# Kernel tuning notes

Hardware: AMD Instinct MI355X
Metric: run time of the kernel (lower is better)

The kernel has to match this reference:

```python
import math, functools
import numpy as np
import jax
import jax.numpy as jnp
from jax import lax

D_MODEL = 1024
BATCH = 2
SEQ = 8192
DEPTH = 2
DEC_BATCH = 128
DEC_SEQ = 4
PAST_LEN = 2048
PAGE_SIZE = 128

MIX_WIDTH = D_MODEL // 2
N_BRANCH = 3
NSA_HEADS = 8
NSA_HD = MIX_WIDTH // NSA_HEADS
NSA_KV = 2
NSA_GRP = NSA_HEADS // NSA_KV
CMP_LEN = 32
CMP_STRIDE = 16
CMP_HIDDEN = 64
SEL_LEN = 64
SEL_TOPK = 16
WINDOW = 512
Q_BLOCK = 128
FORCE_BONUS = 1000.0
GDN_HEADS = 4
GDN_HD = MIX_WIDTH // GDN_HEADS
CONV_W = 4
GDN_CHUNK = 64
RET_HEADS = 4
RET_HD = MIX_WIDTH // RET_HEADS
RET_CHUNK = 128
ROPE_BASE = 10000.0
D_FF = 4 * D_MODEL
PLE_DIM = 256
EPS = 1e-6
NEG = -1e30
IN_SIZES = (NSA_HEADS * NSA_HD, 6 * NSA_KV * NSA_HD, 3 * NSA_HEADS,
            3 * MIX_WIDTH, GDN_HEADS, GDN_HEADS, MIX_WIDTH,
            3 * MIX_WIDTH, MIX_WIDTH, N_BRANCH * D_MODEL)
IN_COLS = sum(IN_SIZES)


def rmsnorm(x, g):
    xf = x.astype(jnp.float32)
    y = xf * lax.rsqrt(jnp.mean(xf * xf, axis=-1, keepdims=True) + EPS)
    return (y * g.astype(jnp.float32)).astype(x.dtype)


def l2norm(x):
    return x * lax.rsqrt(jnp.sum(x * x, axis=-1, keepdims=True) + EPS)


def masked_softmax(s, mask):
    s = jnp.where(mask, s.astype(jnp.float32), NEG)
    return jax.nn.softmax(s, axis=-1) * jnp.any(mask, axis=-1, keepdims=True)


def to_chunks(x, c):
    b, t = x.shape[:2]
    x = x.reshape(b, t // c, c, *x.shape[2:])
    return jnp.swapaxes(jnp.moveaxis(x, 1, 0), 2, 3)


def from_chunks(x):
    x = jnp.moveaxis(jnp.swapaxes(x, 2, 3), 0, 1)
    return x.reshape(x.shape[0], -1, *x.shape[3:])


def rotary(x, pos):
    half = x.shape[-1] // 2
    inv = ROPE_BASE ** (-jnp.linspace(0.0, 1.0, half, dtype=jnp.float32))
    ang = pos.astype(jnp.float32)[:, None] * inv[None, :]
    cos = jnp.cos(ang)[None, :, None, :]
    sin = jnp.sin(ang)[None, :, None, :]
    xf = x.astype(jnp.float32)
    x1, x2 = xf[..., :half], xf[..., half:]
    return jnp.concatenate([x1 * cos - x2 * sin, x2 * cos + x1 * sin], axis=-1)


def compress(k, pe, w1, w2):
    b, t = k.shape[:2]
    nsub = t // CMP_STRIDE
    sub = k[:, :nsub * CMP_STRIDE].reshape(b, nsub, CMP_STRIDE, NSA_KV, NSA_HD)
    blocks = jnp.concatenate([sub[:, :-1], sub[:, 1:]], axis=2) + pe[:, None, :]
    flat = jnp.swapaxes(blocks, 2, 3).reshape(b, nsub - 1, NSA_KV, CMP_LEN * NSA_HD)
    return jax.nn.gelu(flat @ w1) @ w2


def nsa_core(q, q_pos, kc, vc, ks, vs, kw, vw, kw_pos, g):
    bsz, tq = q.shape[:2]
    scale = NSA_HD ** -0.5
    qg = q.reshape(bsz, tq, NSA_KV, NSA_GRP, NSA_HD)
    nc, ns = kc.shape[1], ks.shape[1]
    c_start = jnp.arange(nc) * CMP_STRIDE
    m_c = (c_start[None, :] + CMP_LEN - 1) <= q_pos[:, None]
    p_c = masked_softmax(jnp.einsum('btgjd,bngd->btgjn', qg, kc) * scale, m_c[None, :, None, None, :])
    o_c = jnp.einsum('btgjn,bngd->btgjd', p_c.astype(vc.dtype), vc)
    blk = jnp.arange(ns)
    overlap = ((c_start[:, None] < (blk[None, :] + 1) * SEL_LEN)
               & (blk[None, :] * SEL_LEN < c_start[:, None] + CMP_LEN)).astype(jnp.float32)
    imp = jnp.einsum('btgn,ns->btgs', jnp.sum(p_c, axis=3), overlap)
    valid = blk[None, :] * SEL_LEN <= q_pos[:, None]
    cur = q_pos[:, None] // SEL_LEN
    forced = (blk[None, :] == 0) | (blk[None, :] == cur) | (blk[None, :] == cur - 1)
    score = jnp.where(valid[None, :, None, :], imp + jnp.where(forced, FORCE_BONUS, 0.0)[None, :, None, :], NEG)
    _, idx = lax.top_k(score, min(SEL_TOPK, ns))
    sel_ok = jnp.take_along_axis(jnp.broadcast_to(valid[None, :, None, :], score.shape), idx, axis=-1)
    bi = jnp.arange(bsz)[:, None, None, None]
    gi = jnp.arange(NSA_KV)[None, None, :, None]
    kb = ks[bi, idx, :, gi, :]
    vb = vs[bi, idx, :, gi, :]
    kpos = idx[..., None] * SEL_LEN + jnp.arange(SEL_LEN)
    m_s = sel_ok[..., None] & (kpos <= q_pos[None, :, None, None, None])
    s_s = jnp.einsum('btgjd,btgkld->btgjkl', qg, kb) * scale
    p_s = masked_softmax(s_s.reshape(bsz, tq, NSA_KV, NSA_GRP, -1), m_s.reshape(bsz, tq, NSA_KV, 1, -1))
    o_s = jnp.einsum('btgjkl,btgkld->btgjd', p_s.reshape(s_s.shape).astype(vb.dtype), vb)
    m_w = ((kw_pos[None, :] <= q_pos[:, None]) & (kw_pos[None, :] > q_pos[:, None] - WINDOW)
           & (kw_pos[None, :] >= 0))
    p_w = masked_softmax(jnp.einsum('btgjd,bwgd->btgjw', qg, kw) * scale, m_w[None, :, None, None, :])
    o_w = jnp.einsum('btgjw,bwgd->btgjd', p_w.astype(vw.dtype), vw)
    gg = g.reshape(bsz, tq, NSA_KV, NSA_GRP, 3)
    o = gg[..., 0:1] * o_c + gg[..., 1:2] * o_s + gg[..., 2:3] * o_w
    return o.reshape(bsz, tq, NSA_HEADS * NSA_HD)


def nsa_prompt(q, kv, kvw, g, cmp_pe, cmp_w1, cmp_w2):
    bsz, t = q.shape[:2]
    kc = compress(kv[:, :, 0], cmp_pe[0], cmp_w1[0], cmp_w2[0])
    vc = compress(kv[:, :, 1], cmp_pe[1], cmp_w1[1], cmp_w2[1])
    ks = kv[:, :, 2].reshape(bsz, t // SEL_LEN, SEL_LEN, NSA_KV, NSA_HD)
    vs = kv[:, :, 3].reshape(bsz, t // SEL_LEN, SEL_LEN, NSA_KV, NSA_HD)
    win_pad = jnp.pad(kvw, ((0, 0), (WINDOW, 0), (0, 0), (0, 0), (0, 0)))
    span = WINDOW + Q_BLOCK

    def one_block(blk):
        s0 = blk * Q_BLOCK
        qb = lax.dynamic_slice_in_dim(q, s0, Q_BLOCK, axis=1)
        gb = lax.dynamic_slice_in_dim(g, s0, Q_BLOCK, axis=1)
        wb = lax.dynamic_slice_in_dim(win_pad, s0, span, axis=1)
        q_pos = s0 + jnp.arange(Q_BLOCK)
        kw_pos = s0 - WINDOW + jnp.arange(span)
        return nsa_core(qb, q_pos, kc, vc, ks, vs, wb[:, :, 0], wb[:, :, 1], kw_pos, gb)

    out = lax.map(one_block, jnp.arange(t // Q_BLOCK))
    out = jnp.moveaxis(out, 0, 1).reshape(bsz, t, NSA_HEADS * NSA_HD)
    return out, kv, kvw[:, t - min(WINDOW, t):]


def nsa_sample(q, kv, kvw, g, cache_kv, page_table, cache_win, cmp_pe, cmp_w1, cmp_w2):
    bsz, t = q.shape[:2]
    past = cache_kv[page_table].reshape(bsz, -1, 4, NSA_KV, NSA_HD).astype(kv.dtype)
    full = jnp.concatenate([past, kv], axis=1)
    tk = full.shape[1]
    kc = compress(full[:, :, 0], cmp_pe[0], cmp_w1[0], cmp_w2[0])
    vc = compress(full[:, :, 1], cmp_pe[1], cmp_w1[1], cmp_w2[1])
    ns = -(-tk // SEL_LEN)
    sel = jnp.pad(full[:, :, 2:4], ((0, 0), (0, ns * SEL_LEN - tk), (0, 0), (0, 0), (0, 0)))
    sel = sel.reshape(bsz, ns, SEL_LEN, 2, NSA_KV, NSA_HD)
    win = jnp.concatenate([cache_win.astype(kvw.dtype), kvw], axis=1)
    wk = cache_win.shape[1]
    kw_pos = PAST_LEN - wk + jnp.arange(wk + t)
    q_pos = PAST_LEN + jnp.arange(t)
    out = nsa_core(q, q_pos, kc, vc, sel[:, :, :, 0], sel[:, :, :, 1], win[:, :, 0], win[:, :, 1], kw_pos, g)
    return out, kv, win[:, win.shape[1] - min(WINDOW, tk):]


def causal_conv(x, prev, w):
    t = x.shape[1]
    xp = jnp.concatenate([prev.astype(x.dtype), x], axis=1)
    y = sum(xp[:, j:j + t] * w[j] for j in range(CONV_W))
    return y, xp[:, t:]


def gated_delta(q, k, v, beta, g, s0):
    c = GDN_CHUNK if q.shape[1] % GDN_CHUNK == 0 else q.shape[1]
    incl = jnp.tril(jnp.ones((c, c), bool))
    strict = jnp.tril(jnp.ones((c, c), bool), -1)
    eye = jnp.eye(c, dtype=jnp.float32)

    def step(s, inp):
        qc, kc, vc, bc, gc = inp
        gcum = jnp.cumsum(gc, axis=-1)
        diff = gcum[..., :, None] - gcum[..., None, :]
        decay = jnp.where(incl, jnp.exp(jnp.where(incl, diff, 0.0)), 0.0)
        a = jnp.where(strict, jnp.einsum('bhik,bhjk->bhij', kc, kc) * decay * bc[..., :, None], 0.0)
        rhs = jnp.concatenate([vc * bc[..., None], kc * (bc * jnp.exp(gcum))[..., None]], axis=-1)
        sol = lax.linalg.triangular_solve(eye + a, rhs, left_side=True, lower=True, unit_diagonal=True)
        u, w = sol[..., :GDN_HD], sol[..., GDN_HD:]
        v_new = u - jnp.einsum('bhik,bhkv->bhiv', w, s)
        qk = jnp.einsum('bhik,bhjk->bhij', qc, kc) * decay
        o = (jnp.einsum('bhik,bhkv->bhiv', qc * jnp.exp(gcum)[..., None], s)
             + jnp.einsum('bhij,bhjv->bhiv', qk, v_new))
        glast = gcum[..., -1:]
        s = s * jnp.exp(glast)[..., None] + jnp.einsum('bhjk,bhjv->bhkv', kc * jnp.exp(glast - gcum)[..., None], v_new)
        return s, o

    s, o = lax.scan(step, s0, tuple(to_chunks(a_, c) for a_ in (q, k, v, beta, g)))
    return from_chunks(o), s


def gdn_branch(qkv, a_in, b_in, z, conv_prev, s0, conv_w, a_log, dt_bias, norm_g):
    bsz, t, _ = qkv.shape
    y, conv_state = causal_conv(qkv, conv_prev, conv_w)
    y = jax.nn.silu(y).astype(jnp.float32)
    q, k, v = jnp.split(y, 3, axis=-1)
    shp = (bsz, t, GDN_HEADS, GDN_HD)
    q = l2norm(q.reshape(shp)) * (GDN_HD ** -0.5)
    k = l2norm(k.reshape(shp))
    v = v.reshape(shp)
    beta = jax.nn.sigmoid(b_in.astype(jnp.float32))
    g = -jnp.exp(a_log.astype(jnp.float32)) * jax.nn.softplus(a_in.astype(jnp.float32) + dt_bias.astype(jnp.float32))
    o, s = gated_delta(q, k, v, beta, g, s0.astype(jnp.float32))
    o = rmsnorm(o, norm_g) * jax.nn.silu(z.astype(jnp.float32).reshape(shp))
    return o.reshape(bsz, t, MIX_WIDTH).astype(qkv.dtype), conv_state, s


def retention(qkv, gate, pos, s0):
# ... rest of the reference not shown
```

## Files before the change

kernel.hip:

```cpp
#include <hip/hip_runtime.h>
#include <cstdio>
#include <cstdint>
namespace pg8 {
#define PG8_LAS __attribute__((address_space(3)))
typedef unsigned short bf16_t;
typedef short bf16x8 __attribute__((ext_vector_type(8)));
typedef float f32x4 __attribute__((ext_vector_type(4)));
typedef unsigned u32x4 __attribute__((ext_vector_type(4)));
constexpr int BM = 256, BK = 64, HALF = 128, HTB = HALF * BK * 2  , STAGE_BYTES = 8 * HTB, NXCD = 8, WGM = 8;

__host__ __device__ __forceinline__ int lds_byte(int r, int c) { const int st = (r >> 4) * 2 + (c >> 5), rr = r & 15, cc = c & 31, ob = rr * 64 + cc * 2; return st * 1024 + (ob ^ (((ob >> 9) & 1) << 5)); }
__host__ __device__ __forceinline__ void stage_rc(int b, int& R, int& C) { const int st = b / 1024, sb = b % 1024, swz = sb ^ (((sb >> 9) & 1) << 5); R = (st >> 1) * 16 + swz / 64; C = (st & 1) * 32 + (swz % 64) / 2; }
__host__ __device__ __forceinline__ int perm32(int rho) { const int n = rho >> 4, i = rho & 15; return 8 * (i >> 2) + 4 * n + (i & 3); }

struct Unit { int pm, pn; };
struct Gemm { const bf16_t* A; const bf16_t* Bt; int M, N, K; int lda, ldb; int a_shift, a_off; };

struct StaticOrder {
    int nM, nN, nwg, G, c;
    __host__ __device__ void init(int M, int N, int G_, int c_) { nM = M / BM; nN = N / BM; nwg = nM * nN; G = G_; c = c_; }
    __host__ __device__ bool next(int i, Unit& u) const {
        const long L = (long)i * G + c; if (L >= nwg) return false;
        int wgid = (int)L; { const int q = nwg / NXCD, r = nwg % NXCD, xcd = wgid % NXCD, off = wgid / NXCD; wgid = (xcd < r ? xcd * (q + 1) : r * (q + 1) + (xcd - r) * q) + off; }
        const int nig = WGM * nN, gid = wgid / nig, fm = gid * WGM, gsz = (nM - fm) < WGM ? (nM - fm) : WGM;
// ... 228 lines not shown
            }
    }
};
struct EpiRes {
    static constexpr bool PERM = true, AFTER_DRAIN = false;
    float* XR; bf16* XG; const float* gvec; float* SS; float* T; int mode;
    DI void operator()(const f32x4 (&acc)[2][2][4][2], const Unit& u, int wr, int wc, int fr, int fq) const {
        asm volatile("" : "+v"(fr), "+v"(fq), "+s"(wr), "+s"(wc));
#pragma unroll
        for (int ai = 0; ai < 2; ++ai)
#pragma unroll
            for (int m = 0; m < 4; ++m) {
                const int row = u.pm * 256 + ai * 128 + wr * 64 + m * 16 + fr;
                float ssq = 0.f;
#pragma unroll
                for (int bj = 0; bj < 2; ++bj) {
                    const int col = u.pn * 256 + bj * 128 + wc * 32 + 8 * fq;
                    const size_t o = (size_t)row * DM + col;
                    f32x4 a0 = acc[ai][bj][m][0], a1 = acc[ai][bj][m][1];
                    if (mode == 1) { *(f32x4*)(T + o) = a0; *(f32x4*)(T + o + 4) = a1; continue; }
                    f32x4 x0 = *(const f32x4*)(XR + o), x1 = *(const f32x4*)(XR + o + 4);
                    if (mode == 2) { const f32x4 t0 = *(const f32x4*)(T + o), t1 = *(const f32x4*)(T + o + 4);
#pragma unroll
                        for (int e = 0; e < 4; ++e) { a0[e] = t0[e] * sigmoidf_(a0[e]); a1[e] = t1[e] * sigmoidf_(a1[e]); } }
                    x0 += a0; x1 += a1;
                    *(f32x4*)(XR + o) = x0; *(f32x4*)(XR + o + 4) = x1;
                    ssq += (x0[0] * x0[0] + x0[1] * x0[1]) + (x0[2] * x0[2] + x0[3] * x0[3]) + (x1[0] * x1[0] + x1[1] * x1[1]) + (x1[2] * x1[2] + x1[3] * x1[3]);
                    if (XG) { if (gvec) { const f32x4 g0 = *(const f32x4*)(gvec + col), g1 = *(const f32x4*)(gvec + col + 4); x0 *= g0; x1 *= g1; }
                        *(v4u*)(XG + o) = pack8(x0, x1); }
                }
                if (SS) { ssq += shx<16>(ssq, fr + 16 * fq); ssq += shx<32>(ssq, fr + 16 * fq); if (fq == 0) SS[(size_t)row * 16 + u.pn * 4 + wc] = ssq; }
                asm volatile("" ::: "memory");
            }
    }
};
struct EpiUp {
    static constexpr bool PERM = true, AFTER_DRAIN = false;
    bf16* H; const float* SS;
    DI void operator()(const f32x4 (&acc)[2][2][4][2], const Unit& u, int wr, int wc, int fr, int fq) const {
        asm volatile("" : "+v"(fr), "+v"(fq), "+s"(wr), "+s"(wc));
#pragma unroll
        for (int ai = 0; ai < 2; ++ai)
#pragma unroll
            for (int m = 0; m < 4; ++m) {
                const int row = u.pm * 256 + ai * 128 + wr * 64 + m * 16 + fr;
                const float rstd = row_rstd(SS, row, fq, fr + 16 * fq);
#pragma unroll
                for (int bj = 0; bj < 2; ++bj) {
                    const int col = u.pn * 256 + bj * 128 + wc * 32 + 8 * fq;
                    f32x4 v0 = acc[ai][bj][m][0] * rstd, v1 = acc[ai][bj][m][1] * rstd;
#pragma unroll
                    for (int e = 0; e < 4; ++e) { const float a = fmaxf(v0[e], 0.f), b = fmaxf(v1[e], 0.f); v0[e] = a * a; v1[e] = b * b; }
                    *(v4u*)(H + (size_t)row * DFF + col) = pack8(v0, v1);
                }
                asm volatile("" ::: "memory");
            }
    }
};
}
constexpr size_t al256(size_t x) { return (x + 255) & ~(size_t)255; }
constexpr size_t WS_CTL = 0, CTL_ZERO_BYTES = 1u << 20;
constexpr size_t SZ_WIN = (size_t)LDZ * DM * 2, SZ_WBR = (size_t)3072 * 512 * 2, SZ_WO3 = (size_t)DM * 3072 * 2, SZ_WUP = (size_t)DFF * DM * 2, SZ_WDN = (size_t)DM * DFF * 2,
                 SZ_WPL = (size_t)DM * PLE * 2, SZ_WPG = (size_t)DM * DM * 2, SZ_W1T = (size_t)2 * 64 * 2048 * 2, SZ_W2T = (size_t)2 * 64 * 64 * 2;
constexpr size_t WS_WIN = CTL_ZERO_BYTES, WS_WBR = WS_WIN + 2 * SZ_WIN, WS_WO3 = WS_WBR + 2 * SZ_WBR, WS_WUP = WS_WO3 + 2 * SZ_WO3, WS_WDN = WS_WUP + 2 * SZ_WUP,
                 WS_WPL = WS_WDN + 2 * SZ_WDN, WS_WPG = WS_WPL + 2 * SZ_WPL, WS_W1T = WS_WPG + 2 * SZ_WPG, WS_W2T = WS_W1T + 2 * SZ_W1T, WS_ROT = al256(WS_W2T + 2 * SZ_W2T);
constexpr size_t WS_P16 = WS_ROT + (size_t)TP * 64 * 8;
constexpr size_t WS_XR = WS_P16 + (size_t)2 * MROWS * PLE * 2;
constexpr size_t WS_XGA = WS_XR + (size_t)MROWS * DM * 4, WS_XGB = WS_XGA + (size_t)MROWS * DM * 2, WS_XGC = WS_XGB + (size_t)MROWS * DM * 2;
constexpr size_t WS_SSA = WS_XGC + (size_t)MROWS * DM * 2, WS_SSB = WS_SSA + (size_t)MROWS * 64;
constexpr size_t WS_Z = WS_SSB + (size_t)MROWS * 64, WS_ZS = WS_Z + (size_t)MROWS * LDZ * 2;
constexpr size_t WS_MIX = WS_ZS + (size_t)MROWS * 128, WS_GATED = WS_MIX + (size_t)MROWS * 1536 * 2, WS_HMID = WS_GATED + (size_t)MROWS * 3072 * 2;
constexpr size_t WS_TPLE = WS_HMID + (size_t)MROWS * DFF * 2;
constexpr size_t WS_KC = WS_TPLE + (size_t)MROWS * DM * 4;
constexpr size_t WS_KCS = WS_KC + (size_t)2 * 2 * 512 * 2 * 64 * 2;
constexpr int GREC = 73984;
constexpr size_t WS_GREC = WS_KCS + (size_t)2 * 128 * 128 * 2 * 64 * 2;
constexpr size_t WS_OGDN = WS_GREC + (size_t)1024 * GREC;
constexpr size_t WS_RKV = WS_OGDN + (size_t)MROWS * 512 * 4;
constexpr size_t WS_RST = WS_RKV + (size_t)512 * 16384 * 4;
constexpr size_t WS_QR = WS_RST + (size_t)512 * 16384 * 2, WS_KR = WS_QR + (size_t)MP * 512 * 2;
constexpr size_t WS_END = WS_KR + (size_t)MP * 512 * 2;
static_assert(WS_W1T % 256 == 0 && WS_Z % 256 == 0 && WS_GREC % 256 == 0 && WS_RKV % 256 == 0 && WS_KC % 256 == 0 && WS_XR % 256 == 0, "ws alignment");

constexpr int CW_TMO = 0, CW_BAR = 4096;
constexpr int NWAVES = 8, NTHREADS = 512;
constexpr int RING_BYTES = 147456, LDSCTL_OFF = RING_BYTES, MISC_OFF = LDSCTL_OFF + 320, LDS_BYTES = RING_BYTES + 1024;

#define RLX_AGENT __ATOMIC_RELAXED, __HIP_MEMORY_SCOPE_AGENT
#define LDS_WAIT() asm volatile("s_waitcnt lgkmcnt(0)" ::: "memory")
#define VM_WAIT() asm volatile("s_waitcnt vmcnt(0)" ::: "memory")
#define XB_TMO      128
#define XB_XCNT(j)  (256  + 64 * (j))
#define XB_XSUB(j)  (1280 + 64 * (j))
#define XB_XGEN(j)  (2304 + 64 * (j))
#define XB_TOP      3328
#define XB_TOPGEN   3392
#define XCD_BAR_WORDS 3456
#define XB_SPIN_CAP (1u << 18)

__device__ __forceinline__ unsigned xb_ld(unsigned* p)              { return __hip_atomic_load(p, __ATOMIC_RELAXED, __HIP_MEMORY_SCOPE_AGENT); }
__device__ __forceinline__ unsigned xb_add(unsigned* p, unsigned v) { return __hip_atomic_fetch_add(p, v, __ATOMIC_RELAXED, __HIP_MEMORY_SCOPE_AGENT); }
__device__ __forceinline__ unsigned xb_xcc_id() { return (unsigned)__builtin_amdgcn_s_getreg((3 << 11) | 20) & 0xFu; }
#define XB_SPIN(cond, bar) do { unsigned _sp = 0; while (cond) { __builtin_amdgcn_s_sleep(1); \
    if ((++_sp & 255u) == 0u) { if (xb_ld(&(bar)[XB_TMO])) break; if (_sp > XB_SPIN_CAP) { atomicAdd(&(bar)[XB_TMO], 1u); break; } } } } while (0)

struct XcdBarrier {
    unsigned* bar; unsigned x;
    volatile LAS unsigned* st;
};

__device__ __forceinline__ XcdBarrier xcd_barrier_post(unsigned* bar, volatile LAS unsigned* st, bool t0) {
    XcdBarrier b; b.bar = bar; b.x = xb_xcc_id(); b.st = st;
    if (t0) (void)xb_add(&bar[XB_XCNT(b.x)], 1u);
    return b;
}
__device__ __forceinline__ void xcd_barrier_complete(unsigned* bar, unsigned x, unsigned& nloc, unsigned& nx) {
    const unsigned G = gridDim.x * gridDim.y * gridDim.z;
    unsigned sum, cnt, mine, sp = 0u;
    for (;;) {
        sum = 0u; cnt = 0u; mine = 0u;
#pragma unroll
        for (unsigned j = 0; j < 16; ++j) { const unsigned c = xb_ld(&bar[XB_XCNT(j)]); sum += c; cnt += (c > 0u) ? 1u : 0u; mine = (j == x) ? c : mine; }
        if (sum == G) break;
        __builtin_amdgcn_s_sleep(1);
        if ((++sp & 255u) == 0u) { if (xb_ld(&bar[XB_TMO])) break; if (sp > XB_SPIN_CAP) { atomicAdd(&bar[XB_TMO], 1u); break; } }
    }
    nloc = mine > 0u ? mine : 1u; nx = cnt > 0u ? cnt : 1u;
}

__device__ __forceinline__ void xcd_barrier(const XcdBarrier& b, bool t0) {
    asm volatile("s_waitcnt vmcnt(0)" ::: "memory");
    __syncthreads();
    if (t0) {
        unsigned* bar = b.bar;
        __builtin_amdgcn_s_waitcnt(0);
        unsigned nloc = b.st[0], nx = b.st[1];
        if (nloc == 0u) { xcd_barrier_complete(bar, b.x, nloc, nx); b.st[0] = nloc; b.st[1] = nx; }
        const unsigned old = xb_add(&bar[XB_XSUB(b.x)], 1u);
        const unsigned gen = old / nloc;
        if (old + 1u == (gen + 1u) * nloc) {
            __builtin_amdgcn_fence(__ATOMIC_RELEASE, "agent");
            asm volatile("s_waitcnt vmcnt(0)" ::: "memory");
            const unsigned og = xb_add(&bar[XB_TOP], 1u);
            const unsigned tg = og / nx;
            if (og + 1u == (tg + 1u) * nx) xb_add(&bar[XB_TOPGEN], 1u);
            else XB_SPIN(xb_ld(&bar[XB_TOPGEN]) == tg, bar);
            __builtin_amdgcn_fence(__ATOMIC_ACQUIRE, "agent");
            xb_add(&bar[XB_XGEN(b.x)], 1u);
            asm volatile("s_waitcnt vmcnt(0)" ::: "memory");
        } else {
            XB_SPIN(xb_ld(&bar[XB_XGEN(b.x)]) == gen, bar);
            __builtin_amdgcn_fence(__ATOMIC_ACQUIRE, "agent");
            asm volatile("s_waitcnt vmcnt(0)" ::: "memory");
        }
    }
    __syncthreads();
}
typedef const void* const __attribute__((address_space(4)))* kargp_t;
DI const float* KIN(int i) { const float* p = (const float*)((kargp_t)__builtin_amdgcn_kernarg_segment_ptr())[i]; asm volatile("" : "+s"(p)); return p; }
DI float* KOUT() { float* p = (float*)((kargp_t)__builtin_amdgcn_kernarg_segment_ptr())[27]; asm volatile("" : "+s"(p)); return p; }
DI unsigned char* KWS() { unsigned char* p = (unsigned char*)((kargp_t)__builtin_amdgcn_kernarg_segment_ptr())[28]; asm volatile("" : "+s"(p)); return p; }
struct Frame {
    LAS unsigned char* lds;
    gu32* ctl;
    int tid, lane, wave, G, bid;
};
DI bf16x8 ld_frag_g(const bf16* p) { return __builtin_bit_cast(bf16x8, *(const v4u*)p); }
// ... 391 lines not shown
#pragma unroll
            for (int j = 0; j < 4; ++j) dst[j * 128 + d] = siluf_(w[0] * xp[j] + w[1] * xp[j + 1] + w[2] * xp[j + 2] + w[3] * xp[j + 3]);
        }
        __syncthreads();
        {
            LAS float* vp = (wave < 4 ? Lq : Lk) + (wave & 3) * 128;
            const float a = vp[2 * lane], b = vp[2 * lane + 1];
            const float scl = rsqrtf(wave_sum(a * a + b * b, lane) + EPS) * (wave < 4 ? 0.08838834764831845f : 1.f);
            vp[2 * lane] = a * scl; vp[2 * lane + 1] = b * scl;
        }
        if (tid < 4) {
            const float ga = ZS[(size_t)(r0 + tid) * 32 + 24 + h], gb = ZS[(size_t)(r0 + tid) * 32 + 28 + h];
            sc[tid] = __expf(-__expf(KIN(16)[layer * 4 + h]) * softplusf_(ga + KIN(17)[layer * 4 + h])); sc[4 + tid] = sigmoidf_(gb);
        }
        __syncthreads();
        const float* Sin = KIN(5) + ((size_t)((layer * 128 + s) * 4 + h) * 128 + 32 * part) * 128 + dv;
#pragma unroll
        for (int i = 0; i < 32; ++i) S[i] = Sin[(size_t)i * 128];
#pragma unroll
        for (int j = 0; j < 4; ++j) {
            const float a = sc[j], beta = sc[4 + j];
            float p = 0.f;
#pragma unroll
            for (int i = 0; i < 32; ++i) { S[i] *= a; p += Lk[j * 128 + 32 * part + i] * S[i]; }
            red[part * 128 + dv] = p;
            __syncthreads();
            const float delta = beta * (Lv[j * 128 + dv] - ((red[dv] + red[128 + dv]) + (red[256 + dv] + red[384 + dv])));
            __syncthreads();
            float o = 0.f;
#pragma unroll
            for (int i = 0; i < 32; ++i) { S[i] += Lk[j * 128 + 32 * part + i] * delta; o += Lq[j * 128 + 32 * part + i] * S[i]; }
            red[part * 128 + dv] = o;
            __syncthreads();
            if (part == 0) Lo[j * 128 + dv] = (red[dv] + red[128 + dv]) + (red[256 + dv] + red[384 + dv]);
            __syncthreads();
        }
        float* Sout = KOUT() + O_GSS + ((size_t)((layer * 128 + s) * 4 + h) * 128 + 32 * part) * 128 + dv;
#pragma unroll
        for (int i = 0; i < 32; ++i) Sout[(size_t)i * 128] = S[i];
        ((float*)(ws + WS_OGDN))[(size_t)(r0 + part) * 512 + h * 128 + dv] = Lo[part * 128 + dv];
    } else {
        const f32x2* ROT = (const f32x2*)(ws + WS_ROT);
        if (tid < 384) {
            const int pr = tid >> 7, d = tid & 127;
#pragma unroll
            for (int j = 0; j < 4; ++j) {
                const bf16* zp = Z + (size_t)(r0 + j) * LDZ + ZC_RQKV + pr * 512 + h * 128;
                float v = bf2f(zp[d]);
                if (pr < 2) { const f32x2 cs = ROT[(size_t)(2048 + j) * 64 + (d & 63)]; const float o = bf2f(zp[d ^ 64]);
                    v = (d < 64) ? v * cs.x - o * cs.y : v * cs.x + o * cs.y; if (pr == 1) v *= 0.08838834764831845f; }
                (pr == 0 ? Lq : pr == 1 ? Lk : Lv)[j * 128 + d] = v;
            }
        }
        __syncthreads();
        const float gam = __expf(ret_lg(h));
        const float* Sin = KIN(6) + ((size_t)((layer * 128 + s) * 4 + h) * 128 + 32 * part) * 128 + dv;
#pragma unroll
        for (int i = 0; i < 32; ++i) S[i] = Sin[(size_t)i * 128];
#pragma unroll
        for (int j = 0; j < 4; ++j) {
            const float vv = Lv[j * 128 + dv];
            float o = 0.f;
#pragma unroll
            for (int i = 0; i < 32; ++i) { S[i] = S[i] * gam + Lk[j * 128 + 32 * part + i] * vv; o += Lq[j * 128 + 32 * part + i] * S[i]; }
            red[part * 128 + dv] = o;
            __syncthreads();
            if (part == 0) Lo[j * 128 + dv] = (red[dv] + red[128 + dv]) + (red[256 + dv] + red[384 + dv]);
            __syncthreads();
        }
        float* Sout = KOUT() + O_RSS + ((size_t)((layer * 128 + s) * 4 + h) * 128 + 32 * part) * 128 + dv;
#pragma unroll
        for (int i = 0; i < 32; ++i) Sout[(size_t)i * 128] = S[i];
        if (wave < 4) {
            const int j = wave; const float a = Lo[j * 128 + 2 * lane], b = Lo[j * 128 + 2 * lane + 1];
            const float scl = rsqrtf(wave_sum(a * a + b * b, lane) * (1.f / 128.f) + EPS);
            const bf16* gp = Z + (size_t)(r0 + j) * LDZ + ZC_RG + h * 128 + 2 * lane;
            *(unsigned*)((bf16*)(ws + WS_MIX) + (size_t)(r0 + j) * 1536 + 1024 + h * 128 + 2 * lane) = pk2(a * scl * siluf_(bf2f(gp[0])), b * scl * siluf_(bf2f(gp[1])));
        }
    }
    __syncthreads();
}

DI void gdn_scan_chain(Frame& F, int layer, int bh) {
    const int tid = F.tid, lane = F.lane, wave = F.wave, quad = lane >> 4, rl = lane & 15;
    unsigned char* ws = KWS();
    const unsigned char* recb = ws + WS_GREC + (size_t)bh * 128 * GREC;
    LAS unsigned char* L = F.lds;
    constexpr int L_WP = 0, L_QP = 17408, L_KT = 34816, L_UT = 53248, L_QK = 71680;
    f32x4 S[8];
#pragma unroll
    for (int i = 0; i < 8; ++i) S[i] = (f32x4){0.f, 0.f, 0.f, 0.f};
    v4u pf[9]; float egl;
#pragma unroll
    for (int k = 0; k < 9; ++k) pf[k] = *(const v4u*)(recb + (size_t)(tid + 512 * k) * 16);
    egl = *(const float*)(recb + 73728);
    float* OG = (float*)(ws + WS_OGDN);
    const int b = bh >> 2, h = bh & 3;
    for (int c = 0; c < 128; ++c) {
        __syncthreads();
#pragma unroll
        for (int k = 0; k < 9; ++k) {
            const int o = tid * 16 + (k & 1) * 8192;
            const int reg = k >> 1;
            int dst;
            if (reg < 2) dst = (reg == 0 ? L_WP : L_QP) + (o >> 8) * 272 + (o & 255);
            else dst = (reg == 2 ? L_KT : reg == 3 ? L_UT : L_QK) + (o >> 7) * 144 + (o & 127);
            *(LAS v4u*)(L + dst) = pf[k];
        }
        const float eg = egl;
        __syncthreads();
        if (c + 1 < 128) {
            const unsigned char* rn = recb + (size_t)(c + 1) * GREC;
#pragma unroll
            for (int k = 0; k < 9; ++k) pf[k] = *(const v4u*)(rn + (size_t)(tid + 512 * k) * 16);
            egl = *(const float*)(rn + 73728);
        }
        bf16x8 Sb[4];
#pragma unroll
        for (int s = 0; s < 4; ++s) Sb[s] = pack_frag(S[2 * s], S[2 * s + 1]);
        f32x4 vn[4], O[4];
#pragma unroll
        for (int rt = 0; rt < 4; ++rt) {
            f32x4 wsacc = (f32x4){0.f, 0.f, 0.f, 0.f}, o = wsacc;
#pragma unroll
            for (int s = 0; s < 4; ++s) {
                wsacc = mfma16(ld_frag_l(L + L_WP + (16 * rt + rl) * 272 + (32 * s + 8 * quad) * 2), Sb[s], wsacc);
                o = mfma16(ld_frag_l(L + L_QP + (16 * rt + rl) * 272 + (32 * s + 8 * quad) * 2), Sb[s], o);
            }
            const v2u uw = *(const LAS v2u*)(L + L_UT + (16 * wave + rl) * 144 + (16 * rt + 4 * quad) * 2);
            vn[rt][0] = lo_bf(uw.x) - wsacc[0]; vn[rt][1] = hi_bf(uw.x) - wsacc[1]; vn[rt][2] = lo_bf(uw.y) - wsacc[2]; vn[rt][3] = hi_bf(uw.y) - wsacc[3];
            O[rt] = o;
        }
        bf16x8 Vb[2]; Vb[0] = pack_frag(vn[0], vn[1]); Vb[1] = pack_frag(vn[2], vn[3]);
#pragma unroll
        for (int rt = 0; rt < 4; ++rt) {
#pragma unroll
            for (int s2 = 0; s2 < 2; ++s2) O[rt] = mfma16(ld_frag_l(L + L_QK + (16 * rt + rl) * 144 + (32 * s2 + 8 * quad) * 2), Vb[s2], O[rt]);
            const size_t row = (size_t)b * TP + 64 * c + 16 * rt + 4 * quad;
#pragma unroll
            for (int i = 0; i < 4; ++i) OG[(row + i) * 512 + h * 128 + 16 * wave + rl] = O[rt][i];
        }
#pragma unroll
        for (int kt = 0; kt < 8; ++kt) {
            f32x4 a = S[kt] * eg;
#pragma unroll
            for (int s2 = 0; s2 < 2; ++s2) a = mfma16(ld_frag_l(L + L_KT + (16 * kt + rl) * 144 + (32 * s2 + 8 * quad) * 2), Vb[s2], a);
            S[kt] = a;
        }
    }
    float* So = KOUT() + O_GSP + (size_t)(layer * 8 + bh) * 16384;
#pragma unroll
    for (int kt = 0; kt < 8; ++kt)
#pragma unroll
        for (int i = 0; i < 4; ++i) So[(size_t)(16 * kt + 4 * quad + i) * 128 + 16 * wave + rl] = S[kt][i];
    __syncthreads();
}
DI void ret_scan_part(Frame& F, int layer, int r) {
    const int tid = F.tid, bh = r >> 2, dv = tid & 127, dk0 = ((r & 3) * 4 + (tid >> 7)) * 8, h = bh & 3;
    unsigned char* ws = KWS();
    const float* RKV = (const float*)(ws + WS_RKV) + (size_t)bh * 64 * 16384;
    bf16* RST = (bf16*)(ws + WS_RST) + (size_t)bh * 64 * 16384;
    const float cdec = __expf(128.f * ret_lg(h));
    float S[8];
#pragma unroll
    for (int i = 0; i < 8; ++i) S[i] = 0.f;
#pragma unroll 4
    for (int c = 0; c < 64; ++c) {
        v4u w; w.x = pk2(S[0], S[1]); w.y = pk2(S[2], S[3]); w.z = pk2(S[4], S[5]); w.w = pk2(S[6], S[7]);
        *(v4u*)(RST + (size_t)c * 16384 + dv * 128 + dk0) = w;
#pragma unroll
        for (int i = 0; i < 8; ++i) S[i] = S[i] * cdec + RKV[(size_t)c * 16384 + (dk0 + i) * 128 + dv];
    }
    float* So = KOUT() + O_RSP + (size_t)(layer * 8 + bh) * 16384;
#pragma unroll
    for (int i = 0; i < 8; ++i) So[(size_t)(dk0 + i) * 128 + dv] = S[i];
}
constexpr float SM_C = 0.125f * 1.4426950408889634f;
struct AttnState { float m, l; f32x4 O[4]; };
DI void attn_reset(AttnState& st) { st.m = -1e30f; st.l = 0.f;
#pragma unroll
    for (int i = 0; i < 4; ++i) st.O[i] = (f32x4){0.f, 0.f, 0.f, 0.f}; }
DI void qk_tile(const LAS unsigned char* Kt, const bf16x8 (&qf)[2], f32x4 (&s)[4], int rl, int quad) {
#pragma unroll
    for (int kt = 0; kt < 4; ++kt) { f32x4 a = (f32x4){0.f, 0.f, 0.f, 0.f};
#pragma unroll
        for (int kk = 0; kk < 2; ++kk) a = mfma16(ld_frag_l(Kt + (16 * kt + rl) * 144 + kk * 64 + quad * 16), qf[kk], a);
        s[kt] = a; }
}
template <class Mask> DI void attn_step(const LAS unsigned char* Kt, const LAS unsigned char* VT, const bf16x8 (&qf)[2], AttnState& st, const Mask& ok, int rl, int quad) {
    f32x4 s[4]; qk_tile(Kt, qf, s, rl, quad);
    float mx = -3e38f;
#pragma unroll
    for (int kt = 0; kt < 4; ++kt)
#pragma unroll
        for (int i = 0; i < 4; ++i) if (ok(16 * kt + 4 * quad + i)) mx = fmaxf(mx, s[kt][i]);
    const int lane = rl + 16 * quad;
    mx = fmaxf(mx, shx<16>(mx, lane)); mx = fmaxf(mx, shx<32>(mx, lane));
    const float mn = fmaxf(st.m, mx);
    const float alpha = exp2f((st.m - mn) * SM_C);
    float ls = 0.f;
#pragma unroll
    for (int kt = 0; kt < 4; ++kt)
#pragma unroll
        for (int i = 0; i < 4; ++i) { const float p = ok(16 * kt + 4 * quad + i) ? exp2f((s[kt][i] - mn) * SM_C) : 0.f; s[kt][i] = p; ls += p; }
    ls += shx<16>(ls, lane); ls += shx<32>(ls, lane);
    st.l = st.l * alpha + ls; st.m = mn;
#pragma unroll
    for (int dt = 0; dt < 4; ++dt) st.O[dt] *= alpha;
#pragma unroll
    for (int ii = 0; ii < 2; ++ii) {
        const bf16x8 pb = pack_frag(s[2 * ii], s[2 * ii + 1]);
#pragma unroll
        for (int dt = 0; dt < 4; ++dt) {
            const LAS unsigned char* vp = VT + (16 * dt + rl) * 144 + (32 * ii + 4 * quad) * 2;
            st.O[dt] = mfma16(mk_frag(*(const LAS v2u*)vp, *(const LAS v2u*)(vp + 32)), pb, st.O[dt]);
        }
    }
}
DI void attn_accum(f32x4 (&Of)[4], const AttnState& st, float gate) {
    const float sc = st.l > 0.f ? gate / st.l : 0.f;
#pragma unroll
    for (int dt = 0; dt < 4; ++dt) Of[dt] += st.O[dt] * sc;
}
DI void vt_write(LAS unsigned char* VT, int d0, int key, const v4u w) {
    LAS unsigned char* d = VT + d0 * 144 + key * 2;
    *(LAS bf16*)(d) = (bf16)(w.x & 0xffff); *(LAS bf16*)(d + 144) = (bf16)(w.x >> 16); *(LAS bf16*)(d + 2 * 144) = (bf16)(w.y & 0xffff); *(LAS bf16*)(d + 3 * 144) = (bf16)(w.y >> 16);
    *(LAS bf16*)(d + 4 * 144) = (bf16)(w.z & 0xffff); *(LAS bf16*)(d + 5 * 144) = (bf16)(w.z >> 16); *(LAS bf16*)(d + 6 * 144) = (bf16)(w.w & 0xffff); *(LAS bf16*)(d + 7 * 144) = (bf16)(w.w >> 16);
}
DI void stage_wg(LAS unsigned char* Kt, LAS unsigned char* VT, const bf16* kb, const bf16* vb, size_t stride, int tid, bool do_v) {
    const int key = tid >> 3, ch = tid & 7;
    *(LAS v4u*)(Kt + key * 144 + ch * 16) = *(const v4u*)(kb + key * stride + ch * 8);
    if (do_v) vt_write(VT, ch * 8, key, *(const v4u*)(vb + key * stride + ch * 8));
}
DI int top16(float v0, float v1, int lane) {
    int sel = 0;
#pragma unroll 1
    for (int r = 0; r < 16; ++r) {
        float bv; int bi;
        if (v0 >= v1) { bv = v0; bi = lane; } else { bv = v1; bi = lane + 64; }
#define T16_STEP(M) { const float ov = shx<M>(bv, lane); const int oi = shxi<M>(bi, lane); const bool take = (ov > bv) || (ov == bv && oi < bi); bv = take ? ov : bv; bi = take ? oi : bi; }
        T16_STEP(32) T16_STEP(16) T16_STEP(8) T16_STEP(4) T16_STEP(2) T16_STEP(1)
// ... 446 lines not shown
#ifndef PH_B0c
#define PH_B0c 1
#endif
#ifndef PH_B0d
#define PH_B0d 1
#endif
#ifndef PH_SCAN
#define PH_SCAN 1
#endif
#ifndef PH_RSCAN
#define PH_RSCAN 1
#endif
#ifndef PH_NSAP
#define PH_NSAP 1
#endif
#ifndef PH_NSAS
#define PH_NSAS 1
#endif
#ifndef PH_B2
#define PH_B2 1
#endif
#ifndef PH_C
#define PH_C 1
#endif
#ifndef PH_D
#define PH_D 1
#endif
#ifndef PH_E
#define PH_E 1
#endif
#ifndef PH_F
#define PH_F 1
#endif
#ifndef PH_G1
#define PH_G1 1
#endif
#ifndef PH_G2
#define PH_G2 1
#endif
struct Args { const void* in[27]; float* out; unsigned char* ws; };
__global__ void __launch_bounds__(NTHREADS, 2) mk_fwd(Args args) {
    extern __shared__ __attribute__((aligned(16))) unsigned char lds_raw[];
    Frame F;
    F.lds = (LAS unsigned char*)lds_raw;
    F.wave = __builtin_amdgcn_readfirstlane((int)threadIdx.x >> 6); F.lane = 0; F.tid = 0;
    F.G = gridDim.x; F.bid = blockIdx.x;
    F.ctl = (gu32*)(KWS() + WS_CTL);
    { const Frame Fp = fresh(F); for (int u = Fp.tid; u < (LDS_BYTES - LDSCTL_OFF) / 4; u += NTHREADS) ((LAS unsigned*)(F.lds + LDSCTL_OFF))[u] = 0u;
      __syncthreads();
      (void)xcd_barrier_post((unsigned*)(F.ctl + CW_BAR), (volatile LAS unsigned*)(F.lds + MISC_OFF) + 8, Fp.tid == 0); }
    const int G = F.G, bid = F.bid;

        for (int rp_ = 0; rp_ < PH_P0; ++rp_) {
    { Frame Fp = fresh(F); p0_prologue(Fp); }
        }
    GRID_BAR();

    for (int layer = 0; layer < NLAYER; ++layer) {
        for (int rp_ = 0; rp_ < PH_A; ++rp_) {
        {
            const Frame Fg = fresh(F); const int G = Fg.G, bid = Fg.bid;
            unsigned char* ws = KWS();
            pg8::Gemm g{(const bf16*)(ws + WS_XGA), (const bf16*)(ws + WS_WIN + layer * SZ_WIN), MROWS, LDZ, DM, DM, DM, 31, 0};
            pg8::StaticOrder S; S.init(MROWS, LDZ, G, bid);
            epi::EpiA E{(bf16*)(ws + WS_Z), (float*)(ws + WS_ZS), (const float*)(ws + WS_SSA), KOUT(), layer};
            pg8::gemm_phase<epi::EpiA, pg8::StaticOrder, true, true>(Fg.lds, g, S, E, Fg.tid);
        }
        }
        GRID_BAR();
        for (int rp_ = 0; rp_ < PH_B0a; ++rp_) {
        { Frame Fp = fresh(F); for (int u = Fp.bid; u < 1024; u += Fp.G) gdn_prep_unit(Fp, layer, u); }
        }
        for (int rp_ = 0; rp_ < PH_B0b; ++rp_) {
        { Frame Fp = fresh(F); for (int u = Fp.bid; u < 512; u += Fp.G) ret_prep_unit(Fp, layer, u); }
        }
        for (int rp_ = 0; rp_ < PH_B0c; ++rp_) {
        { Frame Fp = fresh(F); for (int u = Fp.bid; u < 1024; u += Fp.G) sample_rec_unit(Fp, layer, u); }
        }
        for (int rp_ = 0; rp_ < PH_B0d; ++rp_) {
        { Frame Fp = fresh(F); for (int t = Fp.bid; t < 256 + 16; t += Fp.G) compress_job(Fp, layer, t); }
        }
        GRID_BAR();
        {
            const Frame Fq = fresh(F); const int G = Fq.G, bid = Fq.bid;
            const bool split = G >= 64;
        for (int rp_ = 0; rp_ < PH_SCAN; ++rp_) {
            if (bid < 8) { Frame Fp = fresh(F); gdn_scan_chain(Fp, layer, Fp.bid); }
        }
        for (int rp_ = 0; rp_ < PH_RSCAN; ++rp_) {
            if (bid >= 8 && bid < 40) { Frame Fp = fresh(F); ret_scan_part(Fp, layer, Fp.bid - 8); }
        }
            const int vb = split ? bid - 40 : bid, NV = split ? G - 40 : G;
            if (vb >= 0) {
        for (int rp_ = 0; rp_ < PH_NSAP; ++rp_) {
                { Frame Fp = fresh(F); for (int u = vb; u < 1024; u += NV) nsa_prompt_unit(Fp, layer, u); }
        }
                __syncthreads();
        for (int rp_ = 0; rp_ < PH_NSAS; ++rp_) {
                { Frame Fp = fresh(F); for (int u = vb; u < 128; u += NV) nsa_sample_unit(Fp, layer, u); }
        }
            }
        }
        GRID_BAR();
        for (int rp_ = 0; rp_ < PH_B2; ++rp_) {
        { Frame Fp = fresh(F); for (int u = Fp.bid; u < 512; u += Fp.G) ret_out_unit(Fp, layer, u); }
        { Frame Fp = fresh(F); for (int r = Fp.bid * NWAVES + Fp.wave; r < MROWS; r += Fp.G * NWAVES) gdn_out_row(Fp, layer, r); }
        }
        GRID_BAR();
        for (int rp_ = 0; rp_ < PH_C; ++rp_) {
        {
            const Frame Fg = fresh(F); const int G = Fg.G, bid = Fg.bid;
            unsigned char* ws = KWS();
            pg8::Gemm g{(const bf16*)(ws + WS_MIX), (const bf16*)(ws + WS_WBR + layer * SZ_WBR), MROWS, 3072, 512, 1536, 512, 2, 1024};
            pg8::StaticOrder S; S.init(MROWS, 3072, G, bid);
            epi::EpiC E{(const bf16*)(ws + WS_Z), (bf16*)(ws + WS_GATED)};
            pg8::gemm_phase<epi::EpiC, pg8::StaticOrder, true, true>(Fg.lds, g, S, E, Fg.tid);
        }
        }
        GRID_BAR();
#if PH_D
        {
            const Frame Fg = fresh(F); const int G = Fg.G, bid = Fg.bid;
            unsigned char* ws = KWS();
            pg8::Gemm g{(const bf16*)(ws + WS_GATED), (const bf16*)(ws + WS_WO3 + layer * SZ_WO3), MROWS, DM, 3072, 3072, 3072, 31, 0};
            pg8::StaticOrder S; S.init(MROWS, DM, G, bid);
            epi::EpiRes E{(float*)(ws + WS_XR), (bf16*)(ws + WS_XGB), KIN(21) + layer * DM, (float*)(ws + WS_SSB), nullptr, 0};
            pg8::gemm_phase<epi::EpiRes, pg8::StaticOrder, true, true>(Fg.lds, g, S, E, Fg.tid);
        }
#endif
        GRID_BAR();
        for (int rp_ = 0; rp_ < PH_E; ++rp_) {
        {
            const Frame Fg = fresh(F); const int G = Fg.G, bid = Fg.bid;
            unsigned char* ws = KWS();
            pg8::Gemm g{(const bf16*)(ws + WS_XGB), (const bf16*)(ws + WS_WUP + layer * SZ_WUP), MROWS, DFF, DM, DM, DM, 31, 0};
            pg8::StaticOrder S; S.init(MROWS, DFF, G, bid);
            epi::EpiUp E{(bf16*)(ws + WS_HMID), (const float*)(ws + WS_SSB)};
            pg8::gemm_phase<epi::EpiUp, pg8::StaticOrder, true, true>(Fg.lds, g, S, E, Fg.tid);
        }
        }
        GRID_BAR();
#if PH_F
        {
            const Frame Fg = fresh(F); const int G = Fg.G, bid = Fg.bid;
            unsigned char* ws = KWS();
            pg8::Gemm g{(const bf16*)(ws + WS_HMID), (const bf16*)(ws + WS_WDN + layer * SZ_WDN), MROWS, DM, DFF, DFF, DFF, 31, 0};
            pg8::StaticOrder S; S.init(MROWS, DM, G, bid);
            epi::EpiRes E{(float*)(ws + WS_XR), (bf16*)(ws + WS_XGC), nullptr, nullptr, nullptr, 0};
            pg8::gemm_phase<epi::EpiRes, pg8::StaticOrder, true, true>(Fg.lds, g, S, E, Fg.tid);
        }
#endif
        GRID_BAR();
        for (int rp_ = 0; rp_ < PH_G1; ++rp_) {
        {
            const Frame Fg = fresh(F); const int G = Fg.G, bid = Fg.bid;
            unsigned char* ws = KWS();
            int kple = PLE; asm volatile("" : "+s"(kple));
            pg8::Gemm g{(const bf16*)(ws + WS_P16) + (size_t)layer * MROWS * PLE, (const bf16*)(ws + WS_WPL + layer * SZ_WPL), MROWS, DM, kple, PLE, PLE, 31, 0};
            pg8::StaticOrder S; S.init(MROWS, DM, G, bid);
            epi::EpiRes E{nullptr, nullptr, nullptr, nullptr, (float*)(ws + WS_TPLE), 1};
            pg8::gemm_phase<epi::EpiRes, pg8::StaticOrder, true, true>(Fg.lds, g, S, E, Fg.tid);
        }
        }
#if PH_G2
        {
            const Frame Fg = fresh(F); const int G = Fg.G, bid = Fg.bid;
            unsigned char* ws = KWS();
            const bool more = layer + 1 < NLAYER;
            pg8::Gemm g{(const bf16*)(ws + WS_XGC), (const bf16*)(ws + WS_WPG + layer * SZ_WPG), MROWS, DM, DM, DM, DM, 31, 0};
            pg8::StaticOrder S; S.init(MROWS, DM, G, bid);
            epi::EpiRes E{(float*)(ws + WS_XR), more ? (bf16*)(ws + WS_XGA) : nullptr, more ? KIN(10) + (layer + 1) * DM : nullptr, more ? (float*)(ws + WS_SSA) : nullptr, (float*)(ws + WS_TPLE), 2};
            pg8::gemm_phase<epi::EpiRes, pg8::StaticOrder, true, true>(Fg.lds, g, S, E, Fg.tid);
        }
#endif
        GRID_BAR();
    }
    { Frame Fp = fresh(F); for (int r = Fp.bid * NWAVES + Fp.wave; r < MROWS; r += Fp.G * NWAVES) final_row(Fp, r); }
}

extern "C" void kernel_launch(void* const* d_in, const int* in_sizes, int n_in, void* d_out, int out_size, void* d_ws, size_t ws_size, hipStream_t stream) {
    static int grid = 0;
    if (grid == 0) {
        if (n_in != 27 || ws_size < WS_END) { fprintf(stderr, "kernel_launch: unexpected shapes (n_in %d out %d ws %zu, need %zu)\n", n_in, out_size, ws_size, (size_t)WS_END); grid = -1; return; }
// ... 16 lines not shown
```

Measured before the change: 5.266 ms.

## Replace static block split in scan phase with atomic dynamic work queue

The phase that ran the GDN scan chains, retention scan parts and NSA prompt/sample units on fixed block ranges now pulls items from a global atomic counter per layer. The long GDN chains are claimed first, NSA prompt units are reordered so the heaviest (longest causal) blocks go early, and retention scans come last. This aims to balance load across the grid instead of reserving dedicated blocks. It adds one atomic fetch-add and two barriers per item, and it relies on the queue counter in the control area being zeroed before each call. A few index registers are also pinned with empty asm constraints.

```diff
diff --git a/kernel.hip b/kernel.hip
--- a/kernel.hip
+++ b/kernel.hip
@@ -334,7 +334,7 @@
 constexpr size_t WS_END = WS_KR + (size_t)MP * 512 * 2;
 static_assert(WS_W1T % 256 == 0 && WS_Z % 256 == 0 && WS_GREC % 256 == 0 && WS_RKV % 256 == 0 && WS_KC % 256 == 0 && WS_XR % 256 == 0, "ws alignment");
 
-constexpr int CW_TMO = 0, CW_BAR = 4096;
+constexpr int CW_TMO = 0, CW_BAR = 4096, CW_QUEUE = 8192;
 constexpr int NWAVES = 8, NTHREADS = 512;
 constexpr int RING_BYTES = 147456, LDSCTL_OFF = RING_BYTES, MISC_OFF = LDSCTL_OFF + 320, LDS_BYTES = RING_BYTES + 1024;
 
@@ -892,7 +892,8 @@
 }
 
 DI void gdn_scan_chain(Frame& F, int layer, int bh) {
-    const int tid = F.tid, lane = F.lane, wave = F.wave, quad = lane >> 4, rl = lane & 15;
+    int lane = F.lane, wave = F.wave; asm volatile("" : "+v"(lane), "+s"(wave));
+    const int tid = wave * 64 + lane, quad = lane >> 4, rl = lane & 15;
     unsigned char* ws = KWS();
     const unsigned char* recb = ws + WS_GREC + (size_t)bh * 128 * GREC;
     LAS unsigned char* L = F.lds;
@@ -966,7 +967,8 @@
     __syncthreads();
 }
 DI void ret_scan_part(Frame& F, int layer, int r) {
-    const int tid = F.tid, bh = r >> 2, dv = tid & 127, dk0 = ((r & 3) * 4 + (tid >> 7)) * 8, h = bh & 3;
+    int tid = F.tid; asm volatile("" : "+v"(tid));
+    const int bh = r >> 2, dv = tid & 127, dk0 = ((r & 3) * 4 + (tid >> 7)) * 8, h = bh & 3;
     unsigned char* ws = KWS();
     const float* RKV = (const float*)(ws + WS_RKV) + (size_t)bh * 64 * 16384;
     bf16* RST = (bf16*)(ws + WS_RST) + (size_t)bh * 64 * 16384;
@@ -1579,23 +1581,21 @@
         }
         GRID_BAR();
         {
-            const Frame Fq = fresh(F); const int G = Fq.G, bid = Fq.bid;
-            const bool split = G >= 64;
-        for (int rp_ = 0; rp_ < PH_SCAN; ++rp_) {
-            if (bid < 8) { Frame Fp = fresh(F); gdn_scan_chain(Fp, layer, Fp.bid); }
-        }
-        for (int rp_ = 0; rp_ < PH_RSCAN; ++rp_) {
-            if (bid >= 8 && bid < 40) { Frame Fp = fresh(F); ret_scan_part(Fp, layer, Fp.bid - 8); }
-        }
-            const int vb = split ? bid - 40 : bid, NV = split ? G - 40 : G;
-            if (vb >= 0) {
-        for (int rp_ = 0; rp_ < PH_NSAP; ++rp_) {
-                { Frame Fp = fresh(F); for (int u = vb; u < 1024; u += NV) nsa_prompt_unit(Fp, layer, u); }
-        }
+            Frame Fp = fresh(F);
+            gu32* qhead = F.ctl + CW_QUEUE + 64 * layer;
+            volatile LAS int* qslot = (volatile LAS int*)(F.lds + MISC_OFF) + 16;
+            constexpr int NQ = (PH_SCAN ? 8 : 0), NP = (PH_NSAP ? 1024 : 0), NS = (PH_NSAS ? 128 : 0), NR = (PH_RSCAN ? 32 : 0);
+            for (;;) {
+                if (Fp.tid == 0) *qslot = (int)__hip_atomic_fetch_add(qhead, 1u, __ATOMIC_RELAXED, __HIP_MEMORY_SCOPE_AGENT);
                 __syncthreads();
-        for (int rp_ = 0; rp_ < PH_NSAS; ++rp_) {
-                { Frame Fp = fresh(F); for (int u = vb; u < 128; u += NV) nsa_sample_unit(Fp, layer, u); }
-        }
+                int it = *qslot;
+                __syncthreads();
+                it = __builtin_amdgcn_readfirstlane(it);
+                if (it >= NQ + NP + NS + NR) break;
+                if (it < NQ) gdn_scan_chain(Fp, layer, it);
+                else if (it < NQ + NP) { const int r = it - NQ; nsa_prompt_unit(Fp, layer, ((r & 3) << 8) | (255 - (r >> 2))); }
+                else if (it < NQ + NP + NS) nsa_sample_unit(Fp, layer, it - NQ - NP);
+                else ret_scan_part(Fp, layer, it - NQ - NP - NS);
             }
         }
         GRID_BAR();
```

Result: faster. 4.988 ms (-5.3%).
